# Kernel tuning notes

Measured on AMD Instinct MI355X. Metric: run time of the kernel, lower is better.

Reference implementation:

```python
import jax
import jax.numpy as jnp
from jax import lax


D_MODEL = 1024
BATCH = 32
SEQ = 2048
DEPTH = 4

GRID_W = 64
CTX_LEN = 256
CONV_W = 256
GMLP_W = 256
GMLP_GROUPS = 4
CHUNK = 128
N_Q_HEADS = 8
N_KV_HEADS = 2
HEAD_DIM = 64
Q_PER_KV = N_Q_HEADS // N_KV_HEADS
ATTN_W = N_Q_HEADS * HEAD_DIM
KV_W = N_KV_HEADS * HEAD_DIM
WINDOW = 128
BLOCK = 128
ROPE_BASE = 10000.0
N_BRANCH = 3
D_FF = 2816
N_MOD = 9
EPS = 1e-6
NEG_INF = -1e30

OFF_CB = 0
OFF_CC = OFF_CB + CONV_W
OFF_CH = OFF_CC + CONV_W
OFF_GU = OFF_CH + CONV_W
OFF_GV = OFF_GU + GMLP_W
OFF_Q = OFF_GV + GMLP_W
OFF_K = OFF_Q + ATTN_W
OFF_V = OFF_K + KV_W
OFF_GATE = OFF_V + KV_W
PROJ_W = OFF_GATE + N_BRANCH * D_MODEL


def rmsnorm(x, g):
    xf = x.astype(jnp.float32)
    y = xf * lax.rsqrt(jnp.mean(xf * xf, axis=-1, keepdims=True) + EPS)
    return (y * g.astype(jnp.float32)).astype(x.dtype)


def layernorm(x, g, b):
    xf = x.astype(jnp.float32)
    mu = jnp.mean(xf, axis=-1, keepdims=True)
    var = jnp.mean(jnp.square(xf - mu), axis=-1, keepdims=True)
    y = (xf - mu) * lax.rsqrt(var + EPS)
    return (y * g.astype(jnp.float32) + b.astype(jnp.float32)).astype(x.dtype)


def ada_in(t, g, shift, scale):
    return rmsnorm(t, g) * (1 + scale) + shift


def swiglu(z, w_in, w_out):
    a, u = jnp.split(z @ w_in, 2, axis=-1)
    return (jax.nn.silu(a) * u) @ w_out


def short_conv(z, w):
    zp = jnp.pad(z, ((0, 0), (1, 1), (0, 0)))
    return zp[:, :-2] * w[0] + zp[:, 1:-1] * w[1] + zp[:, 2:] * w[2]


def chunk_mlp(u, v, ln_g, ln_b, ws, bs):
    b, n, _ = u.shape
    u = jax.nn.gelu(u)
    v = layernorm(jax.nn.gelu(v), ln_g, ln_b)
    vc = v.reshape(b, n // CHUNK, CHUNK, GMLP_GROUPS, GMLP_W // GMLP_GROUPS)
    s = jnp.einsum('gpq,bcqgd->bcpgd', ws, vc) + bs.T[None, None, :, :, None]
    return u * s.reshape(b, n, GMLP_W)


def axial_rope(n, dtype):
    rows = n // GRID_W
    r, col = jnp.meshgrid(jnp.arange(rows), jnp.arange(GRID_W), indexing='ij')
    r = r.reshape(-1).astype(jnp.float32)
    col = col.reshape(-1).astype(jnp.float32)
    half = HEAD_DIM // 2
    inv = ROPE_BASE ** (-jnp.arange(0, half, 2, dtype=jnp.float32) / half)
    ang_r = r[:, None] * inv[None, :]
    ang_c = col[:, None] * inv[None, :]
    ang = jnp.concatenate([ang_r, ang_r, ang_c, ang_c], axis=-1)
    return jnp.cos(ang).astype(dtype), jnp.sin(ang).astype(dtype)


def apply_rope(x, cos, sin):
    xs = x.reshape(x.shape[:-1] + (2, 2, HEAD_DIM // 4))
    rot = jnp.stack([-xs[..., 1, :], xs[..., 0, :]], axis=-2).reshape(x.shape)
    return x * cos[None, :, None, :] + rot * sin[None, :, None, :]


def head_q(proj, q_g):
    q = proj[..., OFF_Q:OFF_K].reshape(proj.shape[:2] + (N_Q_HEADS, HEAD_DIM))
    return rmsnorm(q, q_g)


def head_kv(pkv, k_g):
    shp = pkv.shape[:2] + (N_KV_HEADS, HEAD_DIM)
    k = rmsnorm(pkv[..., :KV_W].reshape(shp), k_g)
    v = pkv[..., KV_W:].reshape(shp)
    return k, v


def windowed_attention(q, k, v, kc, vc, sink):
    b, n = q.shape[:2]
    nb = n // BLOCK
    scale = HEAD_DIM ** -0.5
    qb = q.reshape(b, nb, BLOCK, N_KV_HEADS, Q_PER_KV, HEAD_DIM).transpose(1, 0, 2, 3, 4, 5)
    pad = ((0, 0), (BLOCK, BLOCK), (0, 0), (0, 0))
    kp = jnp.pad(k, pad).reshape(b, nb + 2, BLOCK, N_KV_HEADS, HEAD_DIM)
    vp = jnp.pad(v, pad).reshape(b, nb + 2, BLOCK, N_KV_HEADS, HEAD_DIM)

    def band(t):
        return jnp.concatenate([t[:, :-2], t[:, 1:-1], t[:, 2:]], axis=2).transpose(1, 0, 2, 3, 4)

    ks, vs = band(kp), band(vp)
    blk = jnp.arange(nb)[:, None, None]
    qpos = blk * BLOCK + jnp.arange(BLOCK)[None, :, None]
    kpos = blk * BLOCK - BLOCK + jnp.arange(3 * BLOCK)[None, None, :]
    mask = (jnp.abs(kpos - qpos) <= WINDOW) & (kpos >= 0) & (kpos < n)
    sink_l = sink.astype(jnp.float32).reshape(1, N_KV_HEADS, Q_PER_KV, 1, 1)
    n_band = 3 * BLOCK

    def one_block(args):
        qblk, kblk, vblk, m = args
        s_lat = jnp.einsum('bqhgd,bkhd->bhgqk', qblk, kblk).astype(jnp.float32) * scale
        s_lat = jnp.where(m[None, None, None], s_lat, NEG_INF)
        s_ctx = jnp.einsum('bqhgd,bkhd->bhgqk', qblk, kc).astype(jnp.float32) * scale
        s_snk = jnp.broadcast_to(sink_l, s_lat.shape[:-1] + (1,))
        p = jax.nn.softmax(jnp.concatenate([s_lat, s_ctx, s_snk], axis=-1), axis=-1)
        p_lat = p[..., :n_band].astype(vblk.dtype)
        p_ctx = p[..., n_band:-1].astype(vblk.dtype)
        return (jnp.einsum('bhgqk,bkhd->bqhgd', p_lat, vblk)
                + jnp.einsum('bhgqk,bkhd->bqhgd', p_ctx, vc))

    o = lax.map(one_block, (qb, ks, vs, mask))
    return o.transpose(1, 0, 2, 3, 4, 5).reshape(b, n, ATTN_W)


def context_attention(q, k, v, sink):
    b, n = q.shape[:2]
    scale = HEAD_DIM ** -0.5
    qg = q.reshape(b, n, N_KV_HEADS, Q_PER_KV, HEAD_DIM)
    s = jnp.einsum('bqhgd,bkhd->bhgqk', qg, k).astype(jnp.float32) * scale
    s_snk = jnp.broadcast_to(sink.astype(jnp.float32).reshape(1, N_KV_HEADS, Q_PER_KV, 1, 1), s.shape[:-1] + (1,))
    p = jax.nn.softmax(jnp.concatenate([s, s_snk], axis=-1), axis=-1)[..., :-1].astype(v.dtype)
    return jnp.einsum('bhgqk,bkhd->bqhgd', p, v).reshape(b, n, ATTN_W)


def mixer_merge(proj, y_attn, conv_w, ln_g, ln_b, ws, bs, b_gate, w_bc, w_bg, w_ba, w_o):
    y_conv = proj[..., OFF_CB:OFF_CC] * short_conv(proj[..., OFF_CC:OFF_CH] * proj[..., OFF_CH:OFF_GU], conv_w)
    y_gmlp = chunk_mlp(proj[..., OFF_GU:OFF_GV], proj[..., OFF_GV:OFF_Q], ln_g, ln_b, ws, bs)
    gates = jax.nn.sigmoid(proj[..., OFF_GATE:].reshape(proj.shape[:2] + (N_BRANCH, D_MODEL)) + b_gate)
    merged = (gates[..., 0, :] * (y_conv @ w_bc)
              + gates[..., 1, :] * (y_gmlp @ w_bg)
              + gates[..., 2, :] * (y_attn @ w_ba))
    return merged @ w_o


def setup_inputs(seed: int = 0) -> dict:
    key = jax.random.key(seed)
    ks = jax.random.split(key, 24)

    def nrm(k, shape, scale):
        return jax.random.normal(k, shape, jnp.float32) * scale

    L = DEPTH
    return {
        'x': nrm(ks[0], (BATCH, SEQ, D_MODEL), 1.0),
        'c': nrm(ks[1], (BATCH, D_MODEL), 1.0),
        'ctx': nrm(ks[2], (BATCH, CTX_LEN, D_MODEL), 1.0),
        'c_ctx': nrm(ks[3], (D_MODEL,), 1.0),
        'w_mod': nrm(ks[4], (L, D_MODEL, N_MOD * D_MODEL), 0.5 * D_MODEL ** -0.5),
        'b_mod': nrm(ks[5], (L, N_MOD * D_MODEL), 0.02),
        'norm_g': 1.0 + nrm(ks[6], (L, 3, D_MODEL), 0.02),
        'ffn_w_in': nrm(ks[7], (L, 2, D_MODEL, 2 * D_FF), D_MODEL ** -0.5),
        'ffn_w_out': nrm(ks[8], (L, 2, D_FF, D_MODEL), D_FF ** -0.5),
        'w_in': nrm(ks[9], (L, D_MODEL, PROJ_W), D_MODEL ** -0.5),
        'b_gate': nrm(ks[10], (L, N_BRANCH, D_MODEL), 0.02),
        'conv_w': nrm(ks[11], (L, 3, CONV_W), 3 ** -0.5),
        'gmlp_ln_g': 1.0 + nrm(ks[12], (L, GMLP_W), 0.02),
        'gmlp_ln_b': nrm(ks[13], (L, GMLP_W), 0.02),
        'gmlp_ws': nrm(ks[14], (L, GMLP_GROUPS, CHUNK, CHUNK), CHUNK ** -0.5),
        'gmlp_bs': 1.0 + nrm(ks[15], (L, GMLP_GROUPS, CHUNK), 0.02),
        'q_norm_g': 1.0 + nrm(ks[16], (L, HEAD_DIM), 0.02),
        'k_norm_g': 1.0 + nrm(ks[17], (L, HEAD_DIM), 0.02),
        'attn_sink': nrm(ks[18], (L, N_Q_HEADS), 0.5),
        'w_branch_conv': nrm(ks[19], (L, CONV_W, D_MODEL), CONV_W ** -0.5),
        'w_branch_gmlp': nrm(ks[20], (L, GMLP_W, D_MODEL), GMLP_W ** -0.5),
        'w_branch_attn': nrm(ks[21], (L, ATTN_W, D_MODEL), ATTN_W ** -0.5),
        'w_out': nrm(ks[22], (L, D_MODEL, D_MODEL), D_MODEL ** -0.5),
    }


def reference(x, c, ctx, c_ctx, w_mod, b_mod, norm_g, ffn_w_in, ffn_w_out, w_in, b_gate, conv_w,
              gmlp_ln_g, gmlp_ln_b, gmlp_ws, gmlp_bs, q_norm_g, k_norm_g, attn_sink,
              w_branch_conv, w_branch_gmlp, w_branch_attn, w_out):
    bsz, n, _ = x.shape
    cos, sin = axial_rope(n, x.dtype)
    sc = jax.nn.silu(c)
    scc = jax.nn.silu(c_ctx)
    h, hc = x, ctx
    for l in range(DEPTH):
        last = l == DEPTH - 1
        mx = (sc @ w_mod[l] + b_mod[l]).reshape(bsz, 1, N_MOD, D_MODEL)
        mc = (scc @ w_mod[l] + b_mod[l]).reshape(N_MOD, D_MODEL)
        branch = (conv_w[l], gmlp_ln_g[l], gmlp_ln_b[l], gmlp_ws[l], gmlp_bs[l], b_gate[l],
                  w_branch_conv[l], w_branch_gmlp[l], w_branch_attn[l], w_out[l])

        h = h + 0.5 * mx[:, :, 2] * swiglu(ada_in(h, norm_g[l, 0], mx[:, :, 0], mx[:, :, 1]), ffn_w_in[l, 0], ffn_w_out[l, 0])
        hc = hc + 0.5 * mc[2] * swiglu(ada_in(hc, norm_g[l, 0], mc[0], mc[1]), ffn_w_in[l, 0], ffn_w_out[l, 0])

        zx = ada_in(h, norm_g[l, 1], mx[:, :, 3], mx[:, :, 4])
        zc = ada_in(hc, norm_g[l, 1], mc[3], mc[4])
        px = zx @ w_in[l]
        qx = apply_rope(head_q(px, q_norm_g[l]), cos, sin)
        kx, vx = head_kv(px[..., OFF_K:OFF_GATE], k_norm_g[l])
        kx = apply_rope(kx, cos, sin)
        if last:
            kc, vc = head_kv(zc @ w_in[l][:, OFF_K:OFF_GATE], k_norm_g[l])
        else:
            pc = zc @ w_in[l]
            kc, vc = head_kv(pc[..., OFF_K:OFF_GATE], k_norm_g[l])
        ya = windowed_attention(qx, kx, vx, kc, vc, attn_sink[l])
        h = h + mx[:, :, 5] * mixer_merge(px, ya, *branch)
        if not last:
            yc = context_attention(head_q(pc, q_norm_g[l]), kc, vc, attn_sink[l])
            hc = hc + mc[5] * mixer_merge(pc, yc, *branch)

        h = h + 0.5 * mx[:, :, 8] * swiglu(ada_in(h, norm_g[l, 2], mx[:, :, 6], mx[:, :, 7]), ffn_w_in[l, 1], ffn_w_out[l, 1])
        if not last:
            hc = hc + 0.5 * mc[8] * swiglu(ada_in(hc, norm_g[l, 2], mc[6], mc[7]), ffn_w_in[l, 1], ffn_w_out[l, 1])
    return h
```

## Files before the change

### kernel.hip

```cpp
#include <hip/hip_runtime.h>
#include <hip/hip_cooperative_groups.h>
#include <cstdio>
namespace cg = cooperative_groups;

#ifndef MK_SINGLE
#define MK_SINGLE 1
#endif

#define LAS __attribute__((address_space(3)))
typedef unsigned short bf16_t;
typedef short bf16x8 __attribute__((ext_vector_type(8)));
typedef short bf16x4 __attribute__((ext_vector_type(4)));
typedef float f32x4 __attribute__((ext_vector_type(4)));
typedef unsigned u32x4 __attribute__((ext_vector_type(4)));
typedef unsigned u32x2 __attribute__((ext_vector_type(2)));
typedef float f32x2 __attribute__((ext_vector_type(2)));

constexpr int D = 1024, NB = 32, SEQ = 2048, NL = 4, CTXL = 256, DFF = 2816, PROJ = 5120, NMOD = 9;
constexpr int T_LAT = NB * SEQ, T_CTX = NB * CTXL, T_ALL = T_LAT + T_CTX;
constexpr int H_LAT = T_LAT / 2, H_CTX = T_CTX / 2, TH = H_LAT + H_CTX;
constexpr int TILES_H = TH / 256, TILES_HL = H_LAT / 256;
constexpr int OFF_CB = 0, OFF_CC = 256, OFF_CH = 512, OFF_GU = 768, OFF_GV = 1024, OFF_Q = 1280, OFF_K = 1792, OFF_V = 1920, OFF_GATE = 2048;
constexpr float EPS = 1e-6f;
constexpr float LOG2E = 1.4426950408889634f;

enum { I_X = 0, I_C, I_CTX, I_CCTX, I_WMOD, I_BMOD, I_NORMG, I_FFNIN, I_FFNOUT, I_WIN, I_BGATE, I_CONVW, I_LNG, I_LNB, I_GWS, I_GBS, I_QG, I_KG, I_SINK, I_WBC, I_WBG, I_WBA, I_WOUT, N_IN };

constexpr size_t W_FIN0 = 0, W_FIN1 = 5767168, W_FOUT0 = 11534336, W_FOUT1 = 14417920, W_WIN = 17301504, W_WB = 22544384, W_WO = 23592960, W_GWS = 24641536, W_LAYER = 24707072;
constexpr size_t WS_WT = 0;
constexpr size_t WS_MOD = WS_WT + NL * W_LAYER * 2;
constexpr size_t WS_ROPE = WS_MOD + (size_t)NL * 33 * 9216 * 4;
constexpr size_t WS_HC = WS_ROPE + 8192;
constexpr size_t WS_A = WS_HC + (size_t)T_CTX * D * 4;
constexpr size_t WS_R1 = WS_A + (size_t)T_ALL * D * 2;
constexpr size_t WS_VTL = WS_R1 + (size_t)T_ALL * DFF * 2;
constexpr size_t WS_VTC = WS_VTL + (size_t)16 * 2 * 64 * 2048 * 2;
constexpr size_t WS_BAR = WS_VTC + (size_t)16 * 2 * 64 * 256 * 2;
constexpr size_t WS_END = WS_BAR + 16384;

constexpr int LDS_BYTES = 143360;
constexpr int N_PHASES = 1 + 17 * NL;

struct Params {
    const float* in[N_IN];
    float* out;
    unsigned char* ws;
    int ph_lo, ph_hi;
};

__device__ __forceinline__ unsigned cvt_pk_bf16(float lo, float hi) { unsigned r; asm volatile("v_cvt_pk_bf16_f32 %0, %1, %2" : "=v"(r) : "v"(lo), "v"(hi)); return r; }
__device__ __forceinline__ int tid_opaque() { int t = threadIdx.x; asm volatile("" : "+v"(t)); return t; }
__device__ __forceinline__ int bid_opaque() { int b = blockIdx.x; asm volatile("" : "+s"(b)); return b; }
__device__ __forceinline__ float bf_lo(unsigned w) { return __uint_as_float(w << 16); }
__device__ __forceinline__ float bf_hi(unsigned w) { return __uint_as_float(w & 0xffff0000u); }
__device__ __forceinline__ float fast_rcp(float x) { return __builtin_amdgcn_rcpf(x); }
__device__ __forceinline__ float fast_exp2(float x) { return __builtin_amdgcn_exp2f(x); }
__device__ __forceinline__ float sigmoidf_(float x) { return fast_rcp(1.0f + fast_exp2(-x * LOG2E)); }
__device__ __forceinline__ float siluf_(float x) { return x * sigmoidf_(x); }
__device__ __forceinline__ float gelu_tanh(float x) { const float z = 0.7978845608028654f * (x + 0.044715f * x * x * x); return x * sigmoidf_(2.0f * z); }
__device__ __forceinline__ float wave_sum(float v) {
    v += __shfl_xor(v, 1); v += __shfl_xor(v, 2); v += __shfl_xor(v, 4); v += __shfl_xor(v, 8); v += __shfl_xor(v, 16); v += __shfl_xor(v, 32); return v;
}
__device__ __forceinline__ void unpack8(const u32x4 w, float (&f)[8]) {
    f[0] = bf_lo(w.x); f[1] = bf_hi(w.x); f[2] = bf_lo(w.y); f[3] = bf_hi(w.y); f[4] = bf_lo(w.z); f[5] = bf_hi(w.z); f[6] = bf_lo(w.w); f[7] = bf_hi(w.w);
}
__device__ __forceinline__ u32x4 pack8(const float (&f)[8]) {
    u32x4 w; w.x = cvt_pk_bf16(f[0], f[1]); w.y = cvt_pk_bf16(f[2], f[3]); w.z = cvt_pk_bf16(f[4], f[5]); w.w = cvt_pk_bf16(f[6], f[7]); return w;
}

struct RowMap { size_t row0; int is_ctx; int modrow; };
__device__ __forceinline__ RowMap map_row(int u) {
    const int s = u / TH, v = u - s * TH; RowMap r;
    if (v < H_LAT) { r.row0 = (size_t)s * H_LAT + v; r.is_ctx = 0; r.modrow = (int)(r.row0 >> 11); }
    else { r.row0 = (size_t)s * H_CTX + (v - H_LAT); r.is_ctx = 1; r.modrow = 32; }
    return r;
}

namespace pg8 {
constexpr int BM = 256, BK = 64, HALF = 128, HTB = HALF * BK * 2, STAGE_BYTES = 8 * HTB, NXCD = 8, WGM = 8;
__device__ __forceinline__ int lds_byte(int r, int c) { const int st = (r >> 4) * 2 + (c >> 5), rr = r & 15, cc = c & 31, ob = rr * 64 + cc * 2; return st * 1024 + (ob ^ (((ob >> 9) & 1) << 5)); }
__device__ __forceinline__ void stage_rc(int b, int& R, int& C) { const int st = b / 1024, sb = b % 1024, swz = sb ^ (((sb >> 9) & 1) << 5); R = (st >> 1) * 16 + swz / 64; C = (st & 1) * 32 + (swz % 64) / 2; }
__device__ __forceinline__ int perm32(int rho) { const int n = rho >> 4, i = rho & 15; return 8 * (i >> 2) + 4 * n + (i & 3); }

struct Unit { int pm, pn; };
struct Gemm { const bf16_t* A; int lda; const bf16_t* Bt; int ldb; int M, N, K; };

struct StaticOrder {
    int nM, nN, nwg, G, c;
    __device__ void init(int M, int N, int G_, int c_) { nM = M / BM; nN = N / BM; nwg = nM * nN; G = G_; c = c_; }
    __device__ bool next(int i, Unit& u) const {
        const long L = (long)i * G + c; if (L >= nwg) return false;
        int wgid = (int)L; { const int q = nwg / NXCD, r = nwg % NXCD, xcd = wgid % NXCD, off = wgid / NXCD; wgid = (xcd < r ? xcd * (q + 1) : r * (q + 1) + (xcd - r) * q) + off; }
        const int nig = WGM * nN, gid = wgid / nig, fm = gid * WGM, gsz = (nM - fm) < WGM ? (nM - fm) : WGM;
        u.pm = fm + ((wgid % nig) % gsz); u.pn = (wgid % nig) / gsz; return true;
// ... 116 lines not shown
#pragma unroll
            for (int m = 0; m < 4; ++m) {
                float h[8];
#pragma unroll
                for (int n = 0; n < 2; ++n)
#pragma unroll
                    for (int j = 0; j < 4; ++j) h[n * 4 + j] = siluf_(acc[ai][0][m][n][j]) * acc[ai][1][m][n][j];
                *(u32x4*)(O + (size_t)(row0 + ai * HALF + m * 16) * DFF + col0) = pack8(h);
            }
    }
};
struct EpiBf16 {
    static constexpr bool PERM = true, MIDK = false;
    bf16_t* O; int ldc; const float* bias; int bias_col0;
    __device__ __forceinline__ void operator()(const f32x4 (&acc)[2][2][4][2], const Unit& u, int wr, int wc, int fr, int fq) const {
        const int row0 = u.pm * BM + wr * 64 + fr, col0 = u.pn * BM + wc * 32 + 8 * fq;
        const bool hb = (u.pn * BM >= bias_col0);
        f32x4 bv[2][2];
#pragma unroll
        for (int bj = 0; bj < 2; ++bj)
#pragma unroll
            for (int n = 0; n < 2; ++n) bv[bj][n] = hb ? *(const f32x4*)(bias + (col0 - bias_col0) + bj * HALF + 4 * n) : (f32x4){0.f, 0.f, 0.f, 0.f};
#pragma unroll
        for (int ai = 0; ai < 2; ++ai)
#pragma unroll
            for (int m = 0; m < 4; ++m) { bf16_t* rowp = O + (size_t)(row0 + ai * HALF + m * 16) * ldc + col0;
#pragma unroll
                for (int bj = 0; bj < 2; ++bj) { const f32x4 v0 = acc[ai][bj][m][0] + bv[bj][0], v1 = acc[ai][bj][m][1] + bv[bj][1];
                    u32x4 w; w.x = cvt_pk_bf16(v0[0], v0[1]); w.y = cvt_pk_bf16(v0[2], v0[3]); w.z = cvt_pk_bf16(v1[0], v1[1]); w.w = cvt_pk_bf16(v1[2], v1[3]);
                    *(u32x4*)(rowp + bj * HALF) = w; } }
    }
};
struct EpiResid {
    static constexpr bool PERM = false, MIDK = false;
    const float* src_lat; const float* src_ctx; float* dst_lat; float* dst_ctx; const float* mod; int gate_idx; float gscale; int tile0;
    __device__ __forceinline__ void operator()(const f32x4 (&acc)[2][2][4][2], const Unit& u, int wr, int wc, int fr, int fq) const {
        const RowMap rm = map_row((tile0 + u.pm) * BM);
        const float* src = (rm.is_ctx ? src_ctx : src_lat) + rm.row0 * D; float* dst = (rm.is_ctx ? dst_ctx : dst_lat) + rm.row0 * D;
        const float* gp = mod + (size_t)rm.modrow * (NMOD * D) + gate_idx * D;
        const int rloc = wr * 64 + fr, col0 = u.pn * BM + wc * 32 + 4 * fq;
        f32x4 gv[2][2];
#pragma unroll
        for (int bj = 0; bj < 2; ++bj)
#pragma unroll
            for (int n = 0; n < 2; ++n) gv[bj][n] = *(const f32x4*)(gp + col0 + bj * HALF + n * 16) * gscale;
#pragma unroll
        for (int ai = 0; ai < 2; ++ai)
#pragma unroll
            for (int m = 0; m < 4; ++m) { const size_t ro = (size_t)(rloc + ai * HALF + m * 16) * D + col0;
#pragma unroll
                for (int bj = 0; bj < 2; ++bj)
#pragma unroll
                    for (int n = 0; n < 2; ++n) { const f32x4 x = *(const f32x4*)(src + ro + bj * HALF + n * 16);
                        *(f32x4*)(dst + ro + bj * HALF + n * 16) = x + gv[bj][n] * acc[ai][bj][m][n]; } }
    }
};
struct EpiBranch {
    static constexpr bool PERM = true, MIDK = true;
    bf16_t* P;
    __device__ __forceinline__ u32x4 ld_raw(unsigned off) const { return *(const u32x4*)((const char*)P + (size_t)off * 2u); }
    __device__ __forceinline__ void to_e(const u32x4 w, float (&e)[8]) const {
        float x[8]; unpack8(w, x);
#pragma unroll
        for (int j = 0; j < 8; ++j) { const float v = fminf(fmaxf(x[j], -30.f), 30.f); e[j] = fast_exp2(-v * LOG2E); }
    }
    template <int WHICH> __device__ __forceinline__ void mid(f32x4 (&acc)[2][2][4][2], const Unit& u, int wr, int wc, int fr, int fq) const {
        unsigned base = (unsigned)(u.pm * BM + wr * 64 + fr) * PROJ + (unsigned)(u.pn * BM + wc * 32 + 8 * fq) + OFF_GATE + WHICH * D;
        asm volatile("" : "+v"(base));
#pragma unroll
        for (int ai = 0; ai < 2; ++ai)
#pragma unroll
            for (int mp = 0; mp < 2; ++mp) {
                u32x4 wa[2][2], wb[2][2];
#pragma unroll
                for (int mm = 0; mm < 2; ++mm)
#pragma unroll
                    for (int bj = 0; bj < 2; ++bj) { const unsigned o = base + (unsigned)(ai * HALF + (mp * 2 + mm) * 16) * PROJ + bj * HALF; wa[mm][bj] = ld_raw(o); wb[mm][bj] = ld_raw(o + D); }
                __builtin_amdgcn_sched_barrier(0);
#pragma unroll
                for (int mm = 0; mm < 2; ++mm)
#pragma unroll
                    for (int bj = 0; bj < 2; ++bj) { float ea[8], eb[8]; to_e(wa[mm][bj], ea); to_e(wb[mm][bj], eb);
#pragma unroll
                        for (int n = 0; n < 2; ++n)
#pragma unroll
                            for (int j = 0; j < 4; ++j) acc[ai][bj][mp * 2 + mm][n][j] *= (1.0f + eb[n * 4 + j]) * fast_rcp(1.0f + ea[n * 4 + j]); }
                __builtin_amdgcn_sched_barrier(0);
// ... 80 lines not shown
        const float cs = 1.0f + r2 * (-0.5f + r2 * (1.0f / 24 + r2 * (-1.0f / 720 + r2 * (1.0f / 40320 + r2 * (-1.0f / 3628800)))));
        const int q = ((int)kq) & 3;
        const float c = (q == 0) ? cs : (q == 1) ? -sn : (q == 2) ? -cs : sn;
        const float s = (q == 0) ? sn : (q == 1) ? cs : (q == 2) ? -sn : -cs;
        float2* rt = (float2*)(p.ws + WS_ROPE); rt[gi] = make_float2(c, s); } }
    if (bid_opaque() < NL * 36) {
        LAS float* sc = (LAS float*)lds;
        __syncthreads();
        for (int i = tid; i < 33 * D; i += 512) { const int r = i >> 10, k = i & 1023; const float v = (r < 32) ? p.in[I_C][r * D + k] : p.in[I_CCTX][k]; sc[i] = siluf_(v); }
        __syncthreads();
        float* MOD = (float*)(p.ws + WS_MOD);
        for (int it = bid_opaque(); it < NL * 36; it += gridDim.x) {
            const int l = it / 36, cgp = it % 36, n0 = cgp * 256 + lane * 4;
            const float* wp = p.in[I_WMOD] + (size_t)l * D * (NMOD * D) + n0;
            f32x4 a[5];
#pragma unroll
            for (int i = 0; i < 5; ++i) a[i] = (f32x4){0.f, 0.f, 0.f, 0.f};
            for (int k = 0; k < D; k += 4) {
                f32x4 w[4];
#pragma unroll
                for (int kk = 0; kk < 4; ++kk) w[kk] = *(const f32x4*)(wp + (size_t)(k + kk) * (NMOD * D));
#pragma unroll
                for (int i = 0; i < 5; ++i) { const int r = (i < 4) ? wid + 8 * i : 32; const f32x4 s = *(const LAS f32x4*)(sc + r * D + k);
                    a[i] += s[0] * w[0] + s[1] * w[1] + s[2] * w[2] + s[3] * w[3]; }
            }
            const f32x4 bv = *(const f32x4*)(p.in[I_BMOD] + (size_t)l * (NMOD * D) + n0);
#pragma unroll
            for (int i = 0; i < 5; ++i) { const int r = (i < 4) ? wid + 8 * i : 32; if (i < 4 || wid == 0) *(f32x4*)(MOD + ((size_t)l * 33 + r) * (NMOD * D) + n0) = a[i] + bv; }
        }
        __syncthreads();
    }
}

__device__ void phase_norm(const Params& p, int l, int j, const float* hl, const float* hc) {
    const int tid = tid_opaque(), wid = tid >> 6, lane = tid & 63;
    bf16_t* A = (bf16_t*)(p.ws + WS_A);
    const float* MOD = (const float*)(p.ws + WS_MOD) + (size_t)l * 33 * (NMOD * D);
    const float* ng = p.in[I_NORMG] + ((size_t)l * 3 + j) * D;
    for (int u = bid_opaque() * 8 + wid; u < T_ALL; u += gridDim.x * 8) {
        const RowMap rm = map_row(u);
        const float* x = (rm.is_ctx ? hc : hl) + rm.row0 * D;
        const float* sh = MOD + (size_t)rm.modrow * (NMOD * D) + (3 * j) * D; const float* sc = sh + D;
        f32x4 v[4]; float ss = 0.f;
#pragma unroll
        for (int i = 0; i < 4; ++i) { v[i] = *(const f32x4*)(x + i * 256 + lane * 4); ss += v[i][0] * v[i][0] + v[i][1] * v[i][1] + v[i][2] * v[i][2] + v[i][3] * v[i][3]; }
        ss = wave_sum(ss);
        const float rstd = rsqrtf(ss * (1.0f / D) + EPS);
#pragma unroll
        for (int i = 0; i < 4; ++i) { const int k = i * 256 + lane * 4;
            const f32x4 g = *(const f32x4*)(ng + k), s1 = *(const f32x4*)(sc + k), s0 = *(const f32x4*)(sh + k);
            const f32x4 y = v[i] * rstd * g * (s1 + 1.0f) + s0;
            u32x2 w; w.x = cvt_pk_bf16(y[0], y[1]); w.y = cvt_pk_bf16(y[2], y[3]);
            *(u32x2*)(A + (size_t)u * D + k) = w; }
    }
}

__device__ void phase_prep(const Params& p, int l, LAS unsigned char* lds) {
    const int tid = tid_opaque(), wid = tid >> 6, lane = tid & 63;
    bf16_t* P = (bf16_t*)(p.ws + WS_R1);
    bf16_t* VTL = (bf16_t*)(p.ws + WS_VTL); bf16_t* VTC = (bf16_t*)(p.ws + WS_VTC);
    const float* qg = p.in[I_QG] + l * 64; const float* kg = p.in[I_KG] + l * 64;
    LAS bf16_t* Vs = (LAS bf16_t*)lds;
    const LAS f32x2* rts = (const LAS f32x2*)(lds + 20480);
    __syncthreads();
    *(LAS u32x4*)(lds + 20480 + tid * 16) = *(const u32x4*)(p.ws + WS_ROPE + tid * 16);
    __syncthreads();
    const int c = lane & 7, seg = c >> 2, hf = (c >> 1) & 1, i0 = (c & 1) * 8;
    float gq[8], gk[8];
#pragma unroll
    for (int e = 0; e < 8; ++e) { gq[e] = qg[8 * c + e]; gk[e] = kg[8 * c + e]; }
    for (int it = bid_opaque(); it < TH / 64; it += gridDim.x) {
        const int v0 = it * 64; const bool lat = v0 < H_LAT;
        const int prow = (v0 & (SEQ - 1)) >> 6;
        bf16_t* rowb = P + (size_t)(v0 + wid * 8) * PROJ;
        const int qoff = OFF_Q + (lane >> 3) * 64 + 8 * c, koff = OFF_K + ((lane >> 3) & 1) * 64 + 8 * c;
        u32x4 qr[8], kr[8]; unsigned vr[8];
#pragma unroll
        for (int i = 0; i < 8; ++i) { const bf16_t* rp = rowb + (size_t)i * PROJ; qr[i] = *(const u32x4*)(rp + qoff); kr[i] = *(const u32x4*)(rp + koff); vr[i] = *(const unsigned*)(rp + OFF_V + 2 * lane); }
#pragma unroll
        for (int i = 0; i < 8; ++i) {
            const int rl = wid * 8 + i;
            bf16_t* rowp = rowb + (size_t)i * PROJ;
            const int pp = seg ? rl : prow;
            float cs[8], sn[8];
#pragma unroll
            for (int e = 0; e < 8; ++e) { const f32x2 t2 = rts[pp * 16 + i0 + e]; cs[e] = lat ? t2[0] : 1.0f; sn[e] = lat ? t2[1] : 0.0f; }
            { float x[8]; unpack8(qr[i], x);
              float ss = 0.f;
#pragma unroll
              for (int e = 0; e < 8; ++e) ss += x[e] * x[e];
              ss += __shfl_xor(ss, 1); ss += __shfl_xor(ss, 2); ss += __shfl_xor(ss, 4);
              const float rstd = rsqrtf(ss * (1.0f / 64) + EPS); float o[8];
#pragma unroll
              for (int e = 0; e < 8; ++e) { const float y = x[e] * rstd * gq[e]; const float yp = __shfl_xor(y, 2);
                  o[e] = (hf ? (y * cs[e] + yp * sn[e]) : (y * cs[e] - yp * sn[e])) * (0.125f * LOG2E); }
              *(u32x4*)(rowp + qoff) = pack8(o); }
            { float x[8]; unpack8(kr[i], x);
              float ss = 0.f;
#pragma unroll
              for (int e = 0; e < 8; ++e) ss += x[e] * x[e];
              ss += __shfl_xor(ss, 1); ss += __shfl_xor(ss, 2); ss += __shfl_xor(ss, 4);
              const float rstd = rsqrtf(ss * (1.0f / 64) + EPS); float o[8];
#pragma unroll
              for (int e = 0; e < 8; ++e) { const float y = x[e] * rstd * gk[e]; const float yp = __shfl_xor(y, 2);
                  o[e] = hf ? (y * cs[e] + yp * sn[e]) : (y * cs[e] - yp * sn[e]); }
              if (lane < 16) *(u32x4*)(rowp + koff) = pack8(o); }
            { const unsigned w = vr[i];
              Vs[(2 * lane) * 72 + rl] = (bf16_t)(w & 0xffffu); Vs[(2 * lane + 1) * 72 + rl] = (bf16_t)(w >> 16); }
        }
        __syncthreads();
        { const int hd = tid >> 2, ch = tid & 3;
          bf16_t* dst;
          if (lat) { const int bl = v0 >> 11, pos0 = v0 & (SEQ - 1); dst = VTL + ((size_t)bl * 128 + hd) * SEQ + pos0 + ch * 16; }
          else { const int cv = v0 - H_LAT, bl = cv >> 8, pos0 = cv & 255; dst = VTC + ((size_t)bl * 128 + hd) * CTXL + pos0 + ch * 16; }
          const u32x4 a = *(const LAS u32x4*)(Vs + hd * 72 + ch * 16), b = *(const LAS u32x4*)(Vs + hd * 72 + ch * 16 + 8);
          *(u32x4*)dst = a; *(u32x4*)(dst + 8) = b; }
        __syncthreads();
    }
}

struct KeySeg { const bf16_t* K; const bf16_t* Vt; int vstride; int ntiles; int mask; };

__device__ __forceinline__ void attn_item(const Params& p, int l, int hs, int idx) {
    const int tid = tid_opaque(), wid = tid >> 6, lane = tid & 63, fr = lane & 15, fq = lane >> 4;
    const bf16_t* P = (const bf16_t*)(p.ws + WS_R1);
    const bf16_t* VTL = (const bf16_t*)(p.ws + WS_VTL); const bf16_t* VTC = (const bf16_t*)(p.ws + WS_VTC);
    bf16_t* Y = (bf16_t*)(p.ws + WS_A) + (size_t)hs * TH * D;
    int bl, qb, hk; bool lat;
    if (idx < 512) { lat = true; bl = idx >> 5; qb = (idx >> 1) & 15; hk = idx & 1; }
    else { const int j = idx - 512; lat = false; bl = j >> 2; qb = (j >> 1) & 1; hk = j & 1; }
    const int g = wid >> 1, r0 = (wid & 1) * 64, head = hk * 4 + g;
    const int qrow0 = lat ? bl * SEQ + qb * 128 : H_LAT + bl * CTXL + qb * 128;
    const int crow0 = H_LAT + bl * CTXL;
    const bf16_t* vtc = VTC + ((size_t)bl * 2 + hk) * 64 * CTXL;
    const bf16_t* vtl = VTL + ((size_t)bl * 2 + hk) * 64 * SEQ;
    bf16x8 qf[4][2];
    { const bf16_t* qp = P + (size_t)(qrow0 + r0 + fr) * PROJ + OFF_Q + head * 64 + fq * 8;
// ... 24 lines not shown
            const int t0 = tt * 32;
            bf16x8 kf[2][2];
            { const bf16_t* kp = kb_ + (size_t)(t0 + fr) * PROJ + fq * 8;
#pragma unroll
              for (int kb = 0; kb < 2; ++kb)
#pragma unroll
                  for (int ks = 0; ks < 2; ++ks) kf[kb][ks] = *(const bf16x8*)(kp + (size_t)kb * 16 * PROJ + ks * 32); }
            bf16x8 vf[4];
            { const bf16_t* vp = vb_ + (size_t)fr * vstride + t0 + fq * 4;
#pragma unroll
              for (int db = 0; db < 4; ++db) { const bf16x4 lo = *(const bf16x4*)(vp + (size_t)db * 16 * vstride), hi = *(const bf16x4*)(vp + (size_t)db * 16 * vstride + 16);
                  vf[db] = (bf16x8){lo[0], lo[1], lo[2], lo[3], hi[0], hi[1], hi[2], hi[3]}; } }
            f32x4 s[2][4];
#pragma unroll
            for (int kb = 0; kb < 2; ++kb)
#pragma unroll
                for (int nq = 0; nq < 4; ++nq) {
                    s[kb][nq] = __builtin_amdgcn_mfma_f32_16x16x32_bf16(kf[kb][0], qf[nq][0], (f32x4){0.f, 0.f, 0.f, 0.f}, 0, 0, 0);
                    s[kb][nq] = __builtin_amdgcn_mfma_f32_16x16x32_bf16(kf[kb][1], qf[nq][1], s[kb][nq], 0, 0, 0);
                }
            if (mask) {
#pragma unroll
                for (int kb = 0; kb < 2; ++kb)
#pragma unroll
                    for (int nq = 0; nq < 4; ++nq)
#pragma unroll
                        for (int j = 0; j < 4; ++j) { const int t = t0 + kb * 16 + fq * 4 + j, r = r0 + nq * 16 + fr;
                            const bool ok = (mask == 1) ? (t >= r) : (t <= r); if (!ok) s[kb][nq][j] = -1e30f; }
            }
            bf16x8 pf[4];
#pragma unroll
            for (int nq = 0; nq < 4; ++nq) {
                float mx = fmaxf(fmaxf(fmaxf(s[0][nq][0], s[0][nq][1]), fmaxf(s[0][nq][2], s[0][nq][3])), fmaxf(fmaxf(s[1][nq][0], s[1][nq][1]), fmaxf(s[1][nq][2], s[1][nq][3])));
                mx = fmaxf(mx, __shfl_xor(mx, 16)); mx = fmaxf(mx, __shfl_xor(mx, 32));
                const float mn = fmaxf(mrun[nq], mx), alpha = fast_exp2(mrun[nq] - mn); mrun[nq] = mn;
                float pv[8], ps = 0.f;
#pragma unroll
                for (int j = 0; j < 4; ++j) { pv[j] = fast_exp2(s[0][nq][j] - mn); pv[4 + j] = fast_exp2(s[1][nq][j] - mn); ps += pv[j] + pv[4 + j]; }
                lrun[nq] = lrun[nq] * alpha + ps;
                const u32x4 w = pack8(pv); pf[nq] = *(const bf16x8*)&w;
#pragma unroll
                for (int db = 0; db < 4; ++db) o[db][nq] *= alpha;
            }
#pragma unroll
            for (int db = 0; db < 4; ++db)
#pragma unroll
                for (int nq = 0; nq < 4; ++nq) o[db][nq] = __builtin_amdgcn_mfma_f32_16x16x32_bf16(vf[db], pf[nq], o[db][nq], 0, 0, 0);
        }
    }
#pragma unroll
    for (int nq = 0; nq < 4; ++nq) {
        float lt = lrun[nq]; lt += __shfl_xor(lt, 16); lt += __shfl_xor(lt, 32);
        const float inv = 1.0f / lt;
        bf16_t* yp = Y + (size_t)(qrow0 + r0 + nq * 16 + fr) * D + 512 + head * 64 + fq * 4;
#pragma unroll
        for (int db = 0; db < 4; ++db) { u32x2 w; w.x = cvt_pk_bf16(o[db][nq][0] * inv, o[db][nq][1] * inv); w.y = cvt_pk_bf16(o[db][nq][2] * inv, o[db][nq][3] * inv);
            *(u32x2*)(yp + db * 16) = w; }
    }
}

__device__ __forceinline__ void gmlp_conv_item(const Params& p, int l, int hs, int chunk, LAS unsigned char* lds) {
    const int tid = tid_opaque(), wid = tid >> 6, lane = tid & 63, fr = lane & 15, fq = lane >> 4;
    const bf16_t* P = (const bf16_t*)(p.ws + WS_R1);
    bf16_t* Y = (bf16_t*)(p.ws + WS_A) + (size_t)hs * TH * D;
    const int v0 = chunk * 128;
    LAS bf16_t* vT = (LAS bf16_t*)lds;
    { const float* cw = p.in[I_CONVW] + (size_t)l * 3 * 256;
      const bool lat = v0 < H_LAT;
#pragma unroll 2
      for (int i = 0; i < 8; ++i) {
          const int id = i * 512 + tid, pt = id >> 5, cc = (id & 31) * 8, v = v0 + pt;
          const int pos = lat ? (v & (SEQ - 1)) : ((v - H_LAT) & (CTXL - 1)), n = lat ? SEQ : CTXL;
          const bf16_t* rp = P + (size_t)v * PROJ + cc;
          float bv[8], c1[8], h1[8], acc[8];
          unpack8(*(const u32x4*)(rp + OFF_CB), bv); unpack8(*(const u32x4*)(rp + OFF_CC), c1); unpack8(*(const u32x4*)(rp + OFF_CH), h1);
          { const f32x4 wa = *(const f32x4*)(cw + 256 + cc), wb = *(const f32x4*)(cw + 256 + cc + 4);
#pragma unroll
            for (int e = 0; e < 8; ++e) acc[e] = c1[e] * h1[e] * (e < 4 ? wa[e & 3] : wb[e & 3]); }
          if (pos > 0) { float c0[8], h0[8]; unpack8(*(const u32x4*)(rp - PROJ + OFF_CC), c0); unpack8(*(const u32x4*)(rp - PROJ + OFF_CH), h0);
              const f32x4 wa = *(const f32x4*)(cw + cc), wb = *(const f32x4*)(cw + cc + 4);
#pragma unroll
              for (int e = 0; e < 8; ++e) acc[e] += c0[e] * h0[e] * (e < 4 ? wa[e & 3] : wb[e & 3]); }
          if (pos < n - 1) { float c2[8], h2[8]; unpack8(*(const u32x4*)(rp + PROJ + OFF_CC), c2); unpack8(*(const u32x4*)(rp + PROJ + OFF_CH), h2);
              const f32x4 wa = *(const f32x4*)(cw + 512 + cc), wb = *(const f32x4*)(cw + 512 + cc + 4);
#pragma unroll
              for (int e = 0; e < 8; ++e) acc[e] += c2[e] * h2[e] * (e < 4 ? wa[e & 3] : wb[e & 3]); }
#pragma unroll
          for (int e = 0; e < 8; ++e) acc[e] *= bv[e];
          *(u32x4*)(Y + (size_t)v * D + cc) = pack8(acc);
      } }
    { const float* lg = p.in[I_LNG] + l * 256 + 4 * lane; const float* lb = p.in[I_LNB] + l * 256 + 4 * lane;
      const f32x4 g4 = *(const f32x4*)lg, b4 = *(const f32x4*)lb;
      for (int i = 0; i < 16; ++i) {
          const int pt = wid * 16 + i;
          const u32x2 w = *(const u32x2*)(P + (size_t)(v0 + pt) * PROJ + OFF_GV + 4 * lane);
          float x[4] = {gelu_tanh(bf_lo(w.x)), gelu_tanh(bf_hi(w.x)), gelu_tanh(bf_lo(w.y)), gelu_tanh(bf_hi(w.y))};
          const float mu = wave_sum(x[0] + x[1] + x[2] + x[3]) * (1.0f / 256);
          float q = 0.f;
#pragma unroll
          for (int e = 0; e < 4; ++e) { x[e] -= mu; q += x[e] * x[e]; }
          const float rstd = rsqrtf(wave_sum(q) * (1.0f / 256) + EPS);
#pragma unroll
          for (int e = 0; e < 4; ++e) { const float y = x[e] * rstd * g4[e] + b4[e]; vT[(4 * lane + e) * 136 + pt] = (bf16_t)(cvt_pk_bf16(y, 0.f) & 0xffffu); }
      } }
    __syncthreads();
    { const int g = wid >> 1, ph = wid & 1;
      const bf16_t* wsb = (const bf16_t*)(p.ws + WS_WT) + (size_t)l * W_LAYER + W_GWS + (size_t)g * 128 * 128;
      f32x4 acc[4][4];
#pragma unroll
      for (int a = 0; a < 4; ++a)
#pragma unroll
          for (int b = 0; b < 4; ++b) acc[a][b] = (f32x4){0.f, 0.f, 0.f, 0.f};
#pragma unroll
      for (int kk = 0; kk < 4; ++kk) {
          bf16x8 af[4], bfr[4];
#pragma unroll
          for (int db = 0; db < 4; ++db) af[db] = *(const LAS bf16x8*)(vT + (g * 64 + db * 16 + fr) * 136 + kk * 32 + fq * 8);
#pragma unroll
          for (int pb = 0; pb < 4; ++pb) bfr[pb] = *(const bf16x8*)(wsb + (size_t)((ph * 4 + pb) * 16 + fr) * 128 + kk * 32 + fq * 8);
#pragma unroll
          for (int db = 0; db < 4; ++db)
#pragma unroll
              for (int pb = 0; pb < 4; ++pb) acc[db][pb] = __builtin_amdgcn_mfma_f32_16x16x32_bf16(af[db], bfr[pb], acc[db][pb], 0, 0, 0);
      }
      const float* bs = p.in[I_GBS] + (size_t)l * 512 + g * 128;
#pragma unroll
      for (int pb = 0; pb < 4; ++pb) { const int pt = (ph * 4 + pb) * 16 + fr; const float bias = bs[pt];
          const bf16_t* up = P + (size_t)(v0 + pt) * PROJ + OFF_GU + g * 64 + fq * 4;
          bf16_t* yp = Y + (size_t)(v0 + pt) * D + 256 + g * 64 + fq * 4;
#pragma unroll
          for (int db = 0; db < 4; ++db) { const u32x2 w = *(const u32x2*)(up + db * 16);
              const float y0 = gelu_tanh(bf_lo(w.x)) * (acc[db][pb][0] + bias), y1 = gelu_tanh(bf_hi(w.x)) * (acc[db][pb][1] + bias);
              const float y2 = gelu_tanh(bf_lo(w.y)) * (acc[db][pb][2] + bias), y3 = gelu_tanh(bf_hi(w.y)) * (acc[db][pb][3] + bias);
              u32x2 ov; ov.x = cvt_pk_bf16(y0, y1); ov.y = cvt_pk_bf16(y2, y3); *(u32x2*)(yp + db * 16) = ov; } } }
// ... 45 lines not shown
        __builtin_amdgcn_s_waitcnt(0);
        unsigned nloc = st[0], nx = st[1];
        if (nloc == 0u) { xcd_barrier_complete(bar, x, nloc, nx); st[0] = nloc; st[1] = nx; }
        const unsigned old = xb_add(&bar[XB_XSUB(x)], 1u);
        const unsigned gen = old / nloc;
        if (old + 1u == (gen + 1u) * nloc) {
            __builtin_amdgcn_fence(__ATOMIC_RELEASE, "agent");
            asm volatile("s_waitcnt vmcnt(0)" ::: "memory");
            const unsigned og = xb_add(&bar[XB_TOP], 1u);
            const unsigned tg = og / nx;
            if (og + 1u == (tg + 1u) * nx) xb_add(&bar[XB_TOPGEN], 1u);
            else XB_SPIN(xb_ld(&bar[XB_TOPGEN]) == tg, bar);
            __builtin_amdgcn_fence(__ATOMIC_ACQUIRE, "agent");
            xb_add(&bar[XB_XGEN(x)], 1u);
            asm volatile("s_waitcnt vmcnt(0)" ::: "memory");
        } else {
            XB_SPIN(xb_ld(&bar[XB_XGEN(x)]) == gen, bar);
            __builtin_amdgcn_fence(__ATOMIC_ACQUIRE, "agent");
            asm volatile("s_waitcnt vmcnt(0)" ::: "memory");
        }
    }
    __syncthreads();
}

__device__ void run_phase(const Params& p, int ph, LAS unsigned char* lds) {
    if (ph == 0) {
#ifndef SKIP_SETUP
 phase_setup(p, lds);
#endif
 return; }
    const int q = ph - 1, l = q / 17, r = q % 17;
    const bf16_t* W = (const bf16_t*)(p.ws + WS_WT) + (size_t)l * W_LAYER;
    const float* MOD = (const float*)(p.ws + WS_MOD) + (size_t)l * 33 * (NMOD * D);
    float* hc = (float*)(p.ws + WS_HC);
    const bool first = (l == 0 && r <= 2);
    const float* hl_src = first ? p.in[I_X] : p.out; const float* hc_src = first ? p.in[I_CTX] : hc;
    bf16_t* A = (bf16_t*)(p.ws + WS_A); bf16_t* R1 = (bf16_t*)(p.ws + WS_R1);
    if (r == 0 || r == 3 || r == 14) {
#ifndef SKIP_NORM
 phase_norm(p, l, r == 0 ? 0 : (r == 3 ? 1 : 2), hl_src, hc_src);
#endif
 return; }
    if (r == 1 || r == 15) {
        const int j = (r == 1) ? 0 : 1;
        pg8::Gemm g{A, D, W + (j ? W_FIN1 : W_FIN0), D, T_ALL, 2 * DFF, D};
        pg8::EpiSwiglu E{R1};
#ifndef SKIP_UP
        pg8::gemm_phase(lds, g, E);
#endif
        return;
    }
    if (r == 2 || r == 16) {
        const int j = (r == 2) ? 0 : 1;
        pg8::Gemm g{R1, DFF, W + (j ? W_FOUT1 : W_FOUT0), DFF, T_ALL, D, DFF};
        pg8::EpiResid E{hl_src, hc_src, p.out, hc, MOD, j ? 8 : 2, 0.5f, 0};
#ifndef SKIP_DOWN
        pg8::gemm_phase(lds, g, E);
#endif
        return;
    }
    const int hs = (r - 4) / 5, rr = (r - 4) % 5;
    if (rr == 0) { pg8::Gemm g{A + (size_t)hs * TH * D, D, W + W_WIN, D, TH, PROJ, D}; pg8::EpiBf16 E{R1, PROJ, p.in[I_BGATE] + (size_t)l * 3 * D, OFF_GATE};
#ifndef SKIP_PROJ
 pg8::gemm_phase(lds, g, E);
#endif
 return; }
    if (rr == 1) {
#ifndef SKIP_PREP
 phase_prep(p, l, lds);
#endif
 return; }
    if (rr == 2) {
#ifndef SKIP_MIX
 phase_mixers(p, l, hs, lds);
#endif
 return; }
    if (rr == 3) { pg8::Gemm g{A + (size_t)hs * TH * D, D, W + W_WB, D, TH, D, D}; pg8::EpiBranch E{R1};
#ifndef SKIP_BRANCH
 pg8::gemm_phase(lds, g, E);
#endif
 return; }
    { pg8::Gemm g{R1, PROJ, W + W_WO, D, TH, D, D}; pg8::EpiResid E{p.out, hc, p.out, hc, MOD, 5, 1.0f, hs * TILES_H};
#ifndef SKIP_OUT
 pg8::gemm_phase(lds, g, E);
#endif
 }
}

__global__ __launch_bounds__(512, 2) void fwd_megakernel(Params p) {
    extern __shared__ __attribute__((aligned(16))) unsigned char shm[];
    LAS unsigned char* lds = (LAS unsigned char*)shm;
#if MK_SINGLE
    volatile LAS unsigned* bst = (volatile LAS unsigned*)(lds + LDS_BYTES - 16);
    if (threadIdx.x == 0) { bst[0] = 0u; bst[1] = 0u; }
    __syncthreads();
    xcd_barrier_post((unsigned*)(p.ws + WS_BAR));
#endif
    for (int ph = p.ph_lo; ph < p.ph_hi; ++ph) {
#if defined(__HIP_DEVICE_COMPILE__)
        const __attribute__((address_space(4))) char* kp = (const __attribute__((address_space(4))) char*)__builtin_amdgcn_kernarg_segment_ptr();
        asm volatile("" : "+s"(kp));
        const Params lp = *(const Params*)(const char*)kp;
#else
        const Params lp = p;
#endif
        run_phase(lp, ph, lds);
#if MK_SINGLE
        if (ph + 1 < lp.ph_hi) {
            if (ph == 0) cg::this_grid().sync();
            else xcd_barrier((unsigned*)(lp.ws + WS_BAR), (volatile LAS unsigned*)(lds + LDS_BYTES - 16));
        }
#endif
    }
}

// ... 29 lines not shown
```

Baseline: 19.17 ms.

## Keep residual stream in bf16 workspace instead of fp32 output/ctx buffers

Measured after the change: 18.28 ms. 4.6% less time.

```diff
diff --git a/kernel.hip b/kernel.hip
--- a/kernel.hip
+++ b/kernel.hip
@@ -36,7 +36,8 @@
 constexpr size_t WS_VTL = WS_R1 + (size_t)T_ALL * DFF * 2;
 constexpr size_t WS_VTC = WS_VTL + (size_t)16 * 2 * 64 * 2048 * 2;
 constexpr size_t WS_BAR = WS_VTC + (size_t)16 * 2 * 64 * 256 * 2;
-constexpr size_t WS_END = WS_BAR + 16384;
+constexpr size_t WS_H = WS_BAR + 16384;
+constexpr size_t WS_END = WS_H + (size_t)T_ALL * D * 2;
 
 constexpr int LDS_BYTES = 143360;
 constexpr int N_PHASES = 1 + 17 * NL;
@@ -58,8 +59,9 @@
 __device__ __forceinline__ float sigmoidf_(float x) { return fast_rcp(1.0f + fast_exp2(-x * LOG2E)); }
 __device__ __forceinline__ float siluf_(float x) { return x * sigmoidf_(x); }
 __device__ __forceinline__ float gelu_tanh(float x) { const float z = 0.7978845608028654f * (x + 0.044715f * x * x * x); return x * sigmoidf_(2.0f * z); }
-__device__ __forceinline__ float wave_sum(float v) {
-    v += __shfl_xor(v, 1); v += __shfl_xor(v, 2); v += __shfl_xor(v, 4); v += __shfl_xor(v, 8); v += __shfl_xor(v, 16); v += __shfl_xor(v, 32); return v;
+__device__ __forceinline__ float shx(float v, int m, int lane) { return __int_as_float(__builtin_amdgcn_ds_bpermute((lane ^ m) << 2, __float_as_int(v))); }
+__device__ __forceinline__ float wave_sum(float v, int lane) {
+    v += shx(v, 1, lane); v += shx(v, 2, lane); v += shx(v, 4, lane); v += shx(v, 8, lane); v += shx(v, 16, lane); v += shx(v, 32, lane); return v;
 }
 __device__ __forceinline__ void unpack8(const u32x4 w, float (&f)[8]) {
     f[0] = bf_lo(w.x); f[1] = bf_hi(w.x); f[2] = bf_lo(w.y); f[3] = bf_hi(w.y); f[4] = bf_lo(w.z); f[5] = bf_hi(w.z); f[6] = bf_lo(w.w); f[7] = bf_hi(w.w);
@@ -242,27 +244,48 @@
     }
 };
 struct EpiResid {
-    static constexpr bool PERM = false, MIDK = false;
-    const float* src_lat; const float* src_ctx; float* dst_lat; float* dst_ctx; const float* mod; int gate_idx; float gscale; int tile0;
+    static constexpr bool PERM = true, MIDK = false;
+    const float* x_lat; const float* x_ctx; bf16_t* hbuf; float* out; const float* mod; int gate_idx; float gscale; int tile0; int mode;
+    template <int MODE> __device__ __forceinline__ void body(const f32x4 (&acc)[2][2][4][2], const Unit& u, int wr, int wc, int fr, int fq) const {
+        const int urow0 = (tile0 + u.pm) * BM;
+        const RowMap rm = map_row(urow0);
+        const float* gp = mod + (size_t)rm.modrow * (NMOD * D) + gate_idx * D;
+        const int rloc = wr * 64 + fr, col0 = u.pn * BM + wc * 32 + 8 * fq;
+        const float* xs = (rm.is_ctx ? x_ctx : x_lat) + rm.row0 * D + col0;
+        bf16_t* hb = hbuf + (size_t)urow0 * D + col0;
+        float* ob = out + rm.row0 * D + col0;
+        const bool st_ok = (MODE != 2) || !rm.is_ctx;
+        constexpr int MG = (MODE == 0) ? 2 : 4;
+#pragma unroll
+        for (int bj = 0; bj < 2; ++bj) {
+            const f32x4 g0 = *(const f32x4*)(gp + col0 + bj * HALF) * gscale, g1 = *(const f32x4*)(gp + col0 + bj * HALF + 4) * gscale;
+#pragma unroll
+            for (int ai = 0; ai < 2; ++ai)
+#pragma unroll
+                for (int mg = 0; mg < 4; mg += MG) {
+                    f32x4 xf[MODE == 0 ? MG : 1][2]; u32x4 xw[MODE == 0 ? 1 : MG];
+#pragma unroll
+                    for (int mm = 0; mm < MG; ++mm) { const size_t ro = (size_t)(rloc + ai * HALF + (mg + mm) * 16) * D + bj * HALF;
+                        if constexpr (MODE == 0) { xf[mm][0] = *(const f32x4*)(xs + ro); xf[mm][1] = *(const f32x4*)(xs + ro + 4); }
+                        else xw[mm] = *(const u32x4*)(hb + ro); }
+                    __builtin_amdgcn_sched_barrier(0);
+#pragma unroll
+                    for (int mm = 0; mm < MG; ++mm) { const int m = mg + mm; const size_t ro = (size_t)(rloc + ai * HALF + m * 16) * D + bj * HALF;
+                        f32x4 x0, x1;
+                        if constexpr (MODE == 0) { x0 = xf[mm][0]; x1 = xf[mm][1]; }
+                        else { const u32x4 w = xw[mm]; x0 = (f32x4){bf_lo(w.x), bf_hi(w.x), bf_lo(w.y), bf_hi(w.y)}; x1 = (f32x4){bf_lo(w.z), bf_hi(w.z), bf_lo(w.w), bf_hi(w.w)}; }
+                        const f32x4 y0 = x0 + g0 * acc[ai][bj][m][0], y1 = x1 + g1 * acc[ai][bj][m][1];
+                        if constexpr (MODE == 2) { if (st_ok) { *(f32x4*)(ob + ro) = y0; *(f32x4*)(ob + ro + 4) = y1; } }
+                        else { u32x4 w; w.x = cvt_pk_bf16(y0[0], y0[1]); w.y = cvt_pk_bf16(y0[2], y0[3]); w.z = cvt_pk_bf16(y1[0], y1[1]); w.w = cvt_pk_bf16(y1[2], y1[3]); *(u32x4*)(hb + ro) = w; }
+                    }
+                    __builtin_amdgcn_sched_barrier(0);
+                }
+        }
+    }
     __device__ __forceinline__ void operator()(const f32x4 (&acc)[2][2][4][2], const Unit& u, int wr, int wc, int fr, int fq) const {
-        const RowMap rm = map_row((tile0 + u.pm) * BM);
-        const float* src = (rm.is_ctx ? src_ctx : src_lat) + rm.row0 * D; float* dst = (rm.is_ctx ? dst_ctx : dst_lat) + rm.row0 * D;
-        const float* gp = mod + (size_t)rm.modrow * (NMOD * D) + gate_idx * D;
-        const int rloc = wr * 64 + fr, col0 = u.pn * BM + wc * 32 + 4 * fq;
-        f32x4 gv[2][2];
-#pragma unroll
-        for (int bj = 0; bj < 2; ++bj)
-#pragma unroll
-            for (int n = 0; n < 2; ++n) gv[bj][n] = *(const f32x4*)(gp + col0 + bj * HALF + n * 16) * gscale;
-#pragma unroll
-        for (int ai = 0; ai < 2; ++ai)
-#pragma unroll
-            for (int m = 0; m < 4; ++m) { const size_t ro = (size_t)(rloc + ai * HALF + m * 16) * D + col0;
-#pragma unroll
-                for (int bj = 0; bj < 2; ++bj)
-#pragma unroll
-                    for (int n = 0; n < 2; ++n) { const f32x4 x = *(const f32x4*)(src + ro + bj * HALF + n * 16);
-                        *(f32x4*)(dst + ro + bj * HALF + n * 16) = x + gv[bj][n] * acc[ai][bj][m][n]; } }
+        if (mode == 1) body<1>(acc, u, wr, wc, fr, fq);
+        else if (mode == 0) body<0>(acc, u, wr, wc, fr, fq);
+        else body<2>(acc, u, wr, wc, fr, fq);
     }
 };
 struct EpiBranch {
@@ -409,19 +432,26 @@
     }
 }
 
-__device__ void phase_norm(const Params& p, int l, int j, const float* hl, const float* hc) {
+__device__ void phase_norm(const Params& p, int l, int j, bool from_inputs) {
     const int tid = tid_opaque(), wid = tid >> 6, lane = tid & 63;
     bf16_t* A = (bf16_t*)(p.ws + WS_A);
+    const bf16_t* hbuf = (const bf16_t*)(p.ws + WS_H);
     const float* MOD = (const float*)(p.ws + WS_MOD) + (size_t)l * 33 * (NMOD * D);
     const float* ng = p.in[I_NORMG] + ((size_t)l * 3 + j) * D;
     for (int u = bid_opaque() * 8 + wid; u < T_ALL; u += gridDim.x * 8) {
         const RowMap rm = map_row(u);
-        const float* x = (rm.is_ctx ? hc : hl) + rm.row0 * D;
         const float* sh = MOD + (size_t)rm.modrow * (NMOD * D) + (3 * j) * D; const float* sc = sh + D;
         f32x4 v[4]; float ss = 0.f;
-#pragma unroll
-        for (int i = 0; i < 4; ++i) { v[i] = *(const f32x4*)(x + i * 256 + lane * 4); ss += v[i][0] * v[i][0] + v[i][1] * v[i][1] + v[i][2] * v[i][2] + v[i][3] * v[i][3]; }
-        ss = wave_sum(ss);
+        if (from_inputs) { const float* x = (rm.is_ctx ? p.in[I_CTX] : p.in[I_X]) + rm.row0 * D;
+#pragma unroll
+            for (int i = 0; i < 4; ++i) v[i] = *(const f32x4*)(x + i * 256 + lane * 4);
+        } else { const bf16_t* x = hbuf + (size_t)u * D;
+#pragma unroll
+            for (int i = 0; i < 4; ++i) { const u32x2 w = *(const u32x2*)(x + i * 256 + lane * 4); v[i] = (f32x4){bf_lo(w.x), bf_hi(w.x), bf_lo(w.y), bf_hi(w.y)}; }
+        }
+#pragma unroll
+        for (int i = 0; i < 4; ++i) ss += v[i][0] * v[i][0] + v[i][1] * v[i][1] + v[i][2] * v[i][2] + v[i][3] * v[i][3];
+        ss = wave_sum(ss, lane);
         const float rstd = rsqrtf(ss * (1.0f / D) + EPS);
 #pragma unroll
         for (int i = 0; i < 4; ++i) { const int k = i * 256 + lane * 4;
@@ -466,20 +496,20 @@
               float ss = 0.f;
 #pragma unroll
               for (int e = 0; e < 8; ++e) ss += x[e] * x[e];
-              ss += __shfl_xor(ss, 1); ss += __shfl_xor(ss, 2); ss += __shfl_xor(ss, 4);
+              ss += shx(ss, 1, lane); ss += shx(ss, 2, lane); ss += shx(ss, 4, lane);
               const float rstd = rsqrtf(ss * (1.0f / 64) + EPS); float o[8];
 #pragma unroll
-              for (int e = 0; e < 8; ++e) { const float y = x[e] * rstd * gq[e]; const float yp = __shfl_xor(y, 2);
+              for (int e = 0; e < 8; ++e) { const float y = x[e] * rstd * gq[e]; const float yp = shx(y, 2, lane);
                   o[e] = (hf ? (y * cs[e] + yp * sn[e]) : (y * cs[e] - yp * sn[e])) * (0.125f * LOG2E); }
               *(u32x4*)(rowp + qoff) = pack8(o); }
             { float x[8]; unpack8(kr[i], x);
               float ss = 0.f;
 #pragma unroll
               for (int e = 0; e < 8; ++e) ss += x[e] * x[e];
-              ss += __shfl_xor(ss, 1); ss += __shfl_xor(ss, 2); ss += __shfl_xor(ss, 4);
+              ss += shx(ss, 1, lane); ss += shx(ss, 2, lane); ss += shx(ss, 4, lane);
               const float rstd = rsqrtf(ss * (1.0f / 64) + EPS); float o[8];
 #pragma unroll
-              for (int e = 0; e < 8; ++e) { const float y = x[e] * rstd * gk[e]; const float yp = __shfl_xor(y, 2);
+              for (int e = 0; e < 8; ++e) { const float y = x[e] * rstd * gk[e]; const float yp = shx(y, 2, lane);
                   o[e] = hf ? (y * cs[e] + yp * sn[e]) : (y * cs[e] - yp * sn[e]); }
               if (lane < 16) *(u32x4*)(rowp + koff) = pack8(o); }
             { const unsigned w = vr[i];
@@ -570,7 +600,7 @@
 #pragma unroll
             for (int nq = 0; nq < 4; ++nq) {
                 float mx = fmaxf(fmaxf(fmaxf(s[0][nq][0], s[0][nq][1]), fmaxf(s[0][nq][2], s[0][nq][3])), fmaxf(fmaxf(s[1][nq][0], s[1][nq][1]), fmaxf(s[1][nq][2], s[1][nq][3])));
-                mx = fmaxf(mx, __shfl_xor(mx, 16)); mx = fmaxf(mx, __shfl_xor(mx, 32));
+                mx = fmaxf(mx, shx(mx, 16, lane)); mx = fmaxf(mx, shx(mx, 32, lane));
                 const float mn = fmaxf(mrun[nq], mx), alpha = fast_exp2(mrun[nq] - mn); mrun[nq] = mn;
                 float pv[8], ps = 0.f;
 #pragma unroll
@@ -588,7 +618,7 @@
     }
 #pragma unroll
     for (int nq = 0; nq < 4; ++nq) {
-        float lt = lrun[nq]; lt += __shfl_xor(lt, 16); lt += __shfl_xor(lt, 32);
+        float lt = lrun[nq]; lt += shx(lt, 16, lane); lt += shx(lt, 32, lane);
         const float inv = 1.0f / lt;
         bf16_t* yp = Y + (size_t)(qrow0 + r0 + nq * 16 + fr) * D + 512 + head * 64 + fq * 4;
 #pragma unroll
@@ -633,11 +663,11 @@
           const int pt = wid * 16 + i;
           const u32x2 w = *(const u32x2*)(P + (size_t)(v0 + pt) * PROJ + OFF_GV + 4 * lane);
           float x[4] = {gelu_tanh(bf_lo(w.x)), gelu_tanh(bf_hi(w.x)), gelu_tanh(bf_lo(w.y)), gelu_tanh(bf_hi(w.y))};
-          const float mu = wave_sum(x[0] + x[1] + x[2] + x[3]) * (1.0f / 256);
+          const float mu = wave_sum(x[0] + x[1] + x[2] + x[3], lane) * (1.0f / 256);
           float q = 0.f;
 #pragma unroll
           for (int e = 0; e < 4; ++e) { x[e] -= mu; q += x[e] * x[e]; }
-          const float rstd = rsqrtf(wave_sum(q) * (1.0f / 256) + EPS);
+          const float rstd = rsqrtf(wave_sum(q, lane) * (1.0f / 256) + EPS);
 #pragma unroll
           for (int e = 0; e < 4; ++e) { const float y = x[e] * rstd * g4[e] + b4[e]; vT[(4 * lane + e) * 136 + pt] = (bf16_t)(cvt_pk_bf16(y, 0.f) & 0xffffu); }
       } }
@@ -749,13 +779,12 @@
     const int q = ph - 1, l = q / 17, r = q % 17;
     const bf16_t* W = (const bf16_t*)(p.ws + WS_WT) + (size_t)l * W_LAYER;
     const float* MOD = (const float*)(p.ws + WS_MOD) + (size_t)l * 33 * (NMOD * D);
-    float* hc = (float*)(p.ws + WS_HC);
+    bf16_t* HB = (bf16_t*)(p.ws + WS_H);
     const bool first = (l == 0 && r <= 2);
-    const float* hl_src = first ? p.in[I_X] : p.out; const float* hc_src = first ? p.in[I_CTX] : hc;
     bf16_t* A = (bf16_t*)(p.ws + WS_A); bf16_t* R1 = (bf16_t*)(p.ws + WS_R1);
     if (r == 0 || r == 3 || r == 14) {
 #ifndef SKIP_NORM
- phase_norm(p, l, r == 0 ? 0 : (r == 3 ? 1 : 2), hl_src, hc_src);
+ phase_norm(p, l, r == 0 ? 0 : (r == 3 ? 1 : 2), first);
 #endif
  return; }
     if (r == 1 || r == 15) {
@@ -770,7 +799,7 @@
     if (r == 2 || r == 16) {
         const int j = (r == 2) ? 0 : 1;
         pg8::Gemm g{R1, DFF, W + (j ? W_FOUT1 : W_FOUT0), DFF, T_ALL, D, DFF};
-        pg8::EpiResid E{hl_src, hc_src, p.out, hc, MOD, j ? 8 : 2, 0.5f, 0};
+        pg8::EpiResid E{p.in[I_X], p.in[I_CTX], HB, p.out, MOD, j ? 8 : 2, 0.5f, 0, first ? 0 : ((l == NL - 1 && r == 16) ? 2 : 1)};
 #ifndef SKIP_DOWN
         pg8::gemm_phase(lds, g, E);
 #endif
@@ -797,7 +826,7 @@
  pg8::gemm_phase(lds, g, E);
 #endif
  return; }
-    { pg8::Gemm g{R1, PROJ, W + W_WO, D, TH, D, D}; pg8::EpiResid E{p.out, hc, p.out, hc, MOD, 5, 1.0f, hs * TILES_H};
+    { pg8::Gemm g{R1, PROJ, W + W_WO, D, TH, D, D}; pg8::EpiResid E{p.in[I_X], p.in[I_CTX], HB, p.out, MOD, 5, 1.0f, hs * TILES_H, 1};
 #ifndef SKIP_OUT
  pg8::gemm_phase(lds, g, E);
 #endif
```
